# Kernel optimization log

Measured on AMD Instinct MI355X. Metric: run time of the kernel, lower is better.

Reference implementation:

```python
"""Interleaved hybrid decoder trunk: RWKV-7 time mixing and DeepSeek-style sparse attention
(lightning indexer + top-k gathered MLA/MQA attention with a shared T5 relative bias), each
followed by a causal depthwise-conv gated FFN, with DeepNorm post-LayerNorm residuals.

Input  x: (BATCH, SEQ, D_MODEL) float32.
Output   : (BATCH, SEQ, D_MODEL).
Layer i uses mixer (i mod 2): even layers RWKV-7, odd layers DSA. All mixing is causal.
"""
import math
import jax, jax.numpy as jnp
from jax import lax

D_MODEL = 1024
BATCH = 32
SEQ = 2048
DEPTH = 4

N_MIXERS = 2
RWKV_HEAD = 64
RWKV_HEADS = D_MODEL // RWKV_HEAD
DECAY_LORA = 64
AAA_LORA = 64
MV_LORA = 32
GATE_LORA = 160
GN_EPS = 64e-5
N_RWKV_BRANCHES = 6
ATT_HEADS = 16
QK_HEAD = 64
V_HEAD = 64
Q_LORA = 256
KV_LORA = 128
IDX_HEADS = 8
IDX_DIM = 64
TOPK_MAX = 256
Q_BLOCK = 128
DSA_IN = Q_LORA + KV_LORA + IDX_DIM + IDX_HEADS
REL_BUCKETS = 32
REL_MAX_DIST = 128
D_FF = 2816
CONV_W = 3
DN_ALPHA = (2 * DEPTH) ** 0.25
DN_BETA = (8 * DEPTH) ** -0.25
LN_EPS = 1e-5


def layer_norm(x, g, b, eps=LN_EPS):
    xf = x.astype(jnp.float32)
    mu = xf.mean(-1, keepdims=True)
    var = jnp.square(xf - mu).mean(-1, keepdims=True)
    return ((xf - mu) * lax.rsqrt(var + eps) * g + b).astype(x.dtype)


def rms_norm(x, g, eps=1e-6):
    xf = x.astype(jnp.float32)
    return (xf * lax.rsqrt(jnp.square(xf).mean(-1, keepdims=True) + eps) * g).astype(x.dtype)


def token_shift(x):
    return jnp.pad(x, ((0, 0), (1, 0), (0, 0)))[:, :-1]


def t5_bucket(dist):
    n = jnp.maximum(dist, 0)
    max_exact = REL_BUCKETS // 2
    nf = jnp.maximum(n, 1).astype(jnp.float32)
    large = max_exact + (jnp.log(nf / max_exact) / math.log(REL_MAX_DIST / max_exact)
                         * (REL_BUCKETS - max_exact)).astype(jnp.int32)
    large = jnp.minimum(large, REL_BUCKETS - 1)
    return jnp.where(n < max_exact, n, large)


def _wkv7_step(state, inp):
    r_t, w_t, k_t, v_t, a_t, b_t = inp
    sa = jnp.einsum('bhvk,bhk->bhv', state, a_t)
    state = (state * w_t[:, :, None, :] + sa[..., None] * b_t[:, :, None, :]
             + v_t[..., None] * k_t[:, :, None, :])
    y = jnp.einsum('bhvk,bhk->bhv', state, r_t)
    return state, y


def rwkv7_time_mix(x, v_first, vres, mix, w_rkv, w0, w1, w2, a0, a1, a2, g1, g2,
                   k_k, k_a, r_k, lnx_g, lnx_b, w_o):
    B, S, D = x.shape
    H, N = RWKV_HEADS, RWKV_HEAD
    f32 = jnp.float32
    xx = token_shift(x) - x
    xm = x[None] + xx[None] * mix[:, None, None, :]
    r, k, v = jnp.einsum('nbsd,nde->nbse', xm[:3], w_rkv)
    xv, xw, xa, xg = xm[2], xm[3], xm[4], xm[5]
    w_log = -jax.nn.softplus(-(w0 + jnp.tanh(xw @ w1) @ w2)) - 0.5
    decay = jnp.exp(-jnp.exp(w_log.astype(f32)))
    if vres is None:
        v_first = v
    else:
        v0, v1, v2 = vres
        v = v + (v_first - v) * jax.nn.sigmoid(v0 + (xv @ v1) @ v2)
    a = jax.nn.sigmoid(a0 + (xa @ a1) @ a2)
    g = jax.nn.sigmoid(xg @ g1) @ g2
    heads = lambda t: t.reshape(B, S, H, N)
    kk = heads(k * k_k).astype(f32)
    kk = kk / jnp.maximum(jnp.sqrt(jnp.sum(kk * kk, -1, keepdims=True)), 1e-12)
    k = k * (1 + (a - 1) * k_a)
    rh, kh, vh, ah = heads(r), heads(k), heads(v), heads(a)
    tm = lambda t: jnp.moveaxis(t.astype(f32), 1, 0)
    xs = (tm(rh), tm(heads(decay)), tm(kh), tm(vh), tm(-kk), tm(kk * ah.astype(f32)))
    state0 = jnp.zeros((B, H, N, N), f32)
    _, y = lax.scan(_wkv7_step, state0, xs)
    y = jnp.moveaxis(y, 0, 1)
    mu = y.mean(-1, keepdims=True)
    var = jnp.square(y - mu).mean(-1, keepdims=True)
    y = ((y - mu) * lax.rsqrt(var + GN_EPS)).reshape(B, S, D) * lnx_g + lnx_b
    bonus = jnp.sum(rh * kh * r_k, -1, keepdims=True) * vh
    y = (y.astype(x.dtype) + bonus.reshape(B, S, D)) * g
    return y @ w_o, v_first


def dsa_attention(x, w_in, q_norm_g, kv_norm_g, w_uq, w_uk, w_uv, w_qidx, kidx_g, kidx_b,
                  rel_bias, w_o):
    B, S, D = x.shape
    H = ATT_HEADS
    topk = min(TOPK_MAX, S // 4)
    h = x @ w_in
    c_q, c_kv, k_idx, w_idx = jnp.split(
        h, [Q_LORA, Q_LORA + KV_LORA, Q_LORA + KV_LORA + IDX_DIM], axis=-1)
    c_q = rms_norm(c_q, q_norm_g)
    c_kv = rms_norm(c_kv, kv_norm_g)
    q = (c_q @ w_uq).reshape(B, S, H, QK_HEAD)
    q_idx = (c_q @ w_qidx).reshape(B, S, IDX_HEADS, IDX_DIM)
    k_idx = layer_norm(k_idx, kidx_g, kidx_b)
    w_idx = w_idx * (IDX_HEADS ** -0.5 * IDX_DIM ** -0.5)
    nb = S // Q_BLOCK
    blk = lambda t: jnp.swapaxes(t.reshape((B, nb, Q_BLOCK) + t.shape[2:]), 0, 1)
    starts = jnp.arange(nb, dtype=jnp.int32) * Q_BLOCK
    key_pos = jnp.arange(S, dtype=jnp.int32)
    qk_scale = QK_HEAD ** -0.5

    def block(args):
        q_b, qi_b, wi_b, t0 = args
        t_pos = t0 + jnp.arange(Q_BLOCK, dtype=jnp.int32)
        s_idx = jnp.einsum('bthd,bsd->bths', qi_b, k_idx)
        score = jnp.einsum('bths,bth->bts', jax.nn.relu(s_idx), wi_b).astype(jnp.float32)
        causal = key_pos[None, :] <= t_pos[:, None]
        score = jnp.where(causal[None], score, -jnp.inf)
        _, sel = lax.top_k(score, topk)
        kv_sel = jax.vmap(lambda c, i: c[i])(c_kv, sel)
        q_abs = jnp.einsum('bthd,hdc->bthc', q_b, w_uk)
        logits = jnp.einsum('bthc,btkc->bhtk', q_abs, kv_sel).astype(jnp.float32) * qk_scale
        dist = t_pos[None, :, None] - sel
        bias = rel_bias[t5_bucket(dist)].astype(jnp.float32)
        logits = logits + jnp.moveaxis(bias, -1, 1)
        logits = jnp.where((dist >= 0)[:, None], logits, -jnp.inf)
        p = jax.nn.softmax(logits, axis=-1).astype(x.dtype)
        o_lat = jnp.einsum('bhtk,btkc->bthc', p, kv_sel)
        o = jnp.einsum('bthc,hcv->bthv', o_lat, w_uv)
        return o.reshape(B, Q_BLOCK, H * V_HEAD)

    o = lax.map(block, (blk(q), blk(q_idx), blk(w_idx), starts))
    o = jnp.swapaxes(o, 0, 1).reshape(B, S, H * V_HEAD)
    return o @ w_o


def conv_ffn(x, w_up, conv_w, conv_b, w_down):
    S = x.shape[1]
    u = x @ w_up
    up = jnp.pad(u, ((0, 0), (CONV_W - 1, 0), (0, 0)))
    u = sum(up[:, j:j + S] * conv_w[j] for j in range(CONV_W)) + conv_b
    gate, val = jnp.split(u, 2, axis=-1)
    return (jax.nn.silu(gate) * val) @ w_down


def setup_inputs(seed: int = 0) -> dict:
    key = jax.random.key(seed)
    ks = iter(jax.random.split(key, 64))
    f32 = jnp.float32
    n = lambda shape, scale: scale * jax.random.normal(next(ks), shape, f32)
    D, H, N = D_MODEL, RWKV_HEADS, RWKV_HEAD
    n_rwkv = (DEPTH + 1) // 2
    n_dsa = DEPTH // 2
    n_vres = max(n_rwkv - 1, 0)
    return {
        "x": n((BATCH, SEQ, D), 1.0),
        "ln_g": 1.0 + n((DEPTH, 2, D), 0.02),
        "ln_b": n((DEPTH, 2, D), 0.02),
        "rwkv_mix": jax.random.uniform(next(ks), (n_rwkv, N_RWKV_BRANCHES, D), f32),
        "rwkv_w_rkv": n((n_rwkv, 3, D, D), D ** -0.5),
        "rwkv_w0": -1.5 + n((n_rwkv, D), 1.0),
        "rwkv_w1": n((n_rwkv, D, DECAY_LORA), D ** -0.5),
        "rwkv_w2": n((n_rwkv, DECAY_LORA, D), 0.5 * DECAY_LORA ** -0.5),
        "rwkv_a0": n((n_rwkv, D), 0.1),
        "rwkv_a1": n((n_rwkv, D, AAA_LORA), D ** -0.5),
        "rwkv_a2": n((n_rwkv, AAA_LORA, D), 0.5 * AAA_LORA ** -0.5),
        "rwkv_v0": n((n_vres, D), 0.1),
        "rwkv_v1": n((n_vres, D, MV_LORA), D ** -0.5),
        "rwkv_v2": n((n_vres, MV_LORA, D), 0.5 * MV_LORA ** -0.5),
        "rwkv_g1": n((n_rwkv, D, GATE_LORA), D ** -0.5),
        "rwkv_g2": n((n_rwkv, GATE_LORA, D), GATE_LORA ** -0.5),
        "rwkv_k_k": 0.85 + n((n_rwkv, D), 0.05),
        "rwkv_k_a": 1.0 + n((n_rwkv, D), 0.05),
        "rwkv_r_k": n((n_rwkv, H, N), 0.1),
        "rwkv_lnx_g": 1.0 + n((n_rwkv, D), 0.02),
        "rwkv_lnx_b": n((n_rwkv, D), 0.02),
        "rwkv_w_o": n((n_rwkv, D, D), DN_BETA * D ** -0.5),
        "dsa_w_in": n((n_dsa, D, DSA_IN), D ** -0.5),
        "dsa_q_norm_g": 1.0 + n((n_dsa, Q_LORA), 0.02),
        "dsa_kv_norm_g": 1.0 + n((n_dsa, KV_LORA), 0.02),
        "dsa_w_uq": n((n_dsa, Q_LORA, ATT_HEADS * QK_HEAD), Q_LORA ** -0.5),
        "dsa_w_uk": n((n_dsa, ATT_HEADS, QK_HEAD, KV_LORA), KV_LORA ** -0.5),
        "dsa_w_uv": n((n_dsa, ATT_HEADS, KV_LORA, V_HEAD), KV_LORA ** -0.5),
        "dsa_w_qidx": n((n_dsa, Q_LORA, IDX_HEADS * IDX_DIM), Q_LORA ** -0.5),
        "dsa_kidx_g": 1.0 + n((n_dsa, IDX_DIM), 0.02),
        "dsa_kidx_b": n((n_dsa, IDX_DIM), 0.02),
        "dsa_w_o": n((n_dsa, ATT_HEADS * V_HEAD, D), DN_BETA * (ATT_HEADS * V_HEAD) ** -0.5),
        "rel_bias": n((REL_BUCKETS, ATT_HEADS), 0.5),
        "ffn_w_up": n((DEPTH, D, 2 * D_FF), D ** -0.5),
        "ffn_conv_w": n((DEPTH, CONV_W, 2 * D_FF), CONV_W ** -0.5),
        "ffn_conv_b": n((DEPTH, 2 * D_FF), 0.02),
        "ffn_w_down": n((DEPTH, D_FF, D), DN_BETA * D_FF ** -0.5),
    }


def reference(x, ln_g, ln_b, rwkv_mix, rwkv_w_rkv, rwkv_w0, rwkv_w1, rwkv_w2, rwkv_a0, rwkv_a1,
              rwkv_a2, rwkv_v0, rwkv_v1, rwkv_v2, rwkv_g1, rwkv_g2, rwkv_k_k, rwkv_k_a, rwkv_r_k,
              rwkv_lnx_g, rwkv_lnx_b, rwkv_w_o, dsa_w_in, dsa_q_norm_g, dsa_kv_norm_g, dsa_w_uq,
              dsa_w_uk, dsa_w_uv, dsa_w_qidx, dsa_kidx_g, dsa_kidx_b, dsa_w_o, rel_bias,
              ffn_w_up, ffn_conv_w, ffn_conv_b, ffn_w_down):
    v_first = None
    for i in range(DEPTH):
        j = i // N_MIXERS
        if i % N_MIXERS == 0:
            vres = None if j == 0 else (rwkv_v0[j - 1], rwkv_v1[j - 1], rwkv_v2[j - 1])
            h, v_first = rwkv7_time_mix(
                x, v_first, vres, rwkv_mix[j], rwkv_w_rkv[j], rwkv_w0[j], rwkv_w1[j], rwkv_w2[j],
                rwkv_a0[j], rwkv_a1[j], rwkv_a2[j], rwkv_g1[j], rwkv_g2[j], rwkv_k_k[j],
                rwkv_k_a[j], rwkv_r_k[j], rwkv_lnx_g[j], rwkv_lnx_b[j], rwkv_w_o[j])
        else:
            h = dsa_attention(
                x, dsa_w_in[j], dsa_q_norm_g[j], dsa_kv_norm_g[j], dsa_w_uq[j], dsa_w_uk[j],
                dsa_w_uv[j], dsa_w_qidx[j], dsa_kidx_g[j], dsa_kidx_b[j], rel_bias, dsa_w_o[j])
        x = layer_norm(DN_ALPHA * x + h, ln_g[i, 0], ln_b[i, 0])
        f = conv_ffn(x, ffn_w_up[i], ffn_conv_w[i], ffn_conv_b[i], ffn_w_down[i])
        x = layer_norm(DN_ALPHA * x + f, ln_g[i, 1], ln_b[i, 1])
    return x
```

## Files before the change

### kernel.hip

```cpp
#include <hip/hip_runtime.h>
#include <hip/hip_cooperative_groups.h>
#include <cstdio>
namespace cg = cooperative_groups;

constexpr int EXTRA_SYNC = 0;
#ifndef SINGLE_LAUNCH
#define SINGLE_LAUNCH 1
#endif

#define LAS __attribute__((address_space(3)))
typedef _Float16 h16;
typedef _Float16 h16x8 __attribute__((ext_vector_type(8)));
typedef _Float16 h16x4 __attribute__((ext_vector_type(4)));
typedef _Float16 h16x2 __attribute__((ext_vector_type(2)));
typedef float f32x4 __attribute__((ext_vector_type(4)));
typedef float f32x2 __attribute__((ext_vector_type(2)));
typedef unsigned u32x4 __attribute__((ext_vector_type(4)));
typedef unsigned u32x2 __attribute__((ext_vector_type(2)));

constexpr int DM = 1024, SEQ = 2048, NBATCH = 32, MTOK = NBATCH * SEQ;
constexpr int DFF = 2816;
constexpr size_t MiB = (size_t)1 << 20;
constexpr float DN_ALPHA = 1.6817928305074290f;
constexpr int LDS_BYTES = 147456;

constexpr size_t OFF_W = 0;
constexpr size_t OFF_X16 = 118 * MiB;
constexpr size_t OFF_VF = 247 * MiB;
constexpr size_t OFF_R = 375 * MiB;
constexpr size_t WS_NEED = 952 * MiB;
constexpr size_t R_R16 = OFF_R, R_K16 = OFF_R + 128 * MiB, R_V16 = OFF_R + 256 * MiB, R_G16 = OFF_R + 384 * MiB, R_HACT = OFF_R + 512 * MiB;
constexpr size_t F_U16 = OFF_R, F_ACT = OFF_R + 352 * MiB;
constexpr size_t D_HIN = OFF_R, D_O16 = OFF_R, D_QABS = OFF_R + 128 * MiB, D_QIDX = OFF_R + 384 * MiB, D_CQ = OFF_R + 448 * MiB,
                 D_CKV = OFF_R + 480 * MiB, D_CKVT = OFF_R + 496 * MiB, D_KIDX = OFF_R + 512 * MiB, D_WIDX = OFF_R + 520 * MiB, D_MASK = OFF_R + 522 * MiB;

struct Params {
    const float* in[37];
    unsigned char* ws;
    float* out;
    int ph_lo, ph_hi;
    unsigned char prog[64];
};

enum { K_PREP = 0, K_R1, K_R2, K_R3, K_R4, K_LN, K_F1, K_F2, K_F3, K_D1, K_D2, K_D3, K_D4, K_D5, K_D6, K_R0 };
enum { E_RPROJ = 0, E_LORA2, E_RESID, E_ST16, E_ST32, E_QPROJ };
// ... 151 lines not shown
                        if (u.pn < 8) *(u32x4*)((h16*)(ws + D_QABS) + (size_t)rowg * 2048 + col) = pack8(v0, v1);
                        else *(u32x4*)((h16*)(ws + D_QIDX) + (size_t)rowg * 512 + (col - 2048)) = pack8(v0, v1);
                    }
                }
            }
    }
};

__device__ __forceinline__ const char* a_tile(const Gemm& g, int pm, int pn) {
    if (g.amode == 1) { const int row = (pm + g.pm0) * BM; return (const char*)g.A + xrow(row) * 2048; }
    if (g.amode == 2) {
        const int gq = pn >> 2;
        const char* base = gq == 2 ? (const char*)g.A2 : (const char*)g.A + (size_t)gq * ((size_t)MTOK * 1024 * 2);
        return base + (size_t)pm * BM * 2048;
    }
    return (const char*)g.A + (size_t)pm * BM * g.lda * 2;
}

__device__ __forceinline__ void gemm_phase(LAS unsigned char* lds, const Gemm g, const StaticOrder& S, const Epi& E) {
    const int tid = opaque_tid(), wid = __builtin_amdgcn_readfirstlane(tid >> 6), lane = tid & 63, wr = wid >> 2, wc = wid & 3, fr = lane & 15, fq = lane >> 4;
    const int K = g.K, nt = K / BK;
    const bool shiftA = (g.amode == 1);
    unsigned voffA[2], voffB[2];
#pragma unroll
    for (int i = 0; i < 2; ++i) { int R, C; stage_rc(tid * 16 + i * 8192, R, C); const int Rb = (R & ~31) + perm32(R & 31);
        voffA[i] = (unsigned)(R * g.lda + C) * 2u; voffB[i] = (unsigned)(Rb * K + C) * 2u; }
    const size_t kstep = (size_t)(BK * 2);
    const size_t hstepA = (size_t)HALF * g.lda * 2;
    const size_t hstepB = (size_t)HALF * K * 2;
    const size_t tstepB = 2 * hstepB;
// ... 148 lines not shown
        *(u32x4*)(x16 + xrow(row) * 1024 + c8) = pack8(a, b);
    }
    for (size_t idx = gtid; idx < (size_t)NBATCH * 128; idx += nth) {
        const int b = (int)(idx >> 7), c8 = (int)(idx & 127) * 8;
        unsigned z = 0u; asm volatile("" : "+v"(z));
        *(u32x4*)(x16 + (size_t)b * 2049 * 1024 + c8) = (u32x4){z, z, z, z};
    }
    for (size_t idx = gtid; idx < (size_t)2 * 2048 * 256; idx += nth) {
        const int j = (int)(idx >> 19), rem = (int)(idx & 524287), n = rem >> 8, q = rem & 255, h = n >> 7, c = n & 127;
        const float* uq = p.in[25] + (size_t)j * 256 * 1024 + (size_t)q * 1024 + h * 64;
        const float* uk = p.in[26] + (size_t)j * 16 * 64 * 128 + (size_t)h * 64 * 128 + c;
        float s = 0.f;
        for (int d = 0; d < 64; ++d) s += uq[d] * uk[d * 128];
        w_dsa_q(p.ws, j)[(size_t)n * 256 + q] = (h16)(s * 0.18033688011112042f);
    }
    for (size_t idx = gtid; idx < (size_t)2 * 16 * 64 * 128; idx += nth) {
        const int j = (int)(idx >> 17), rem = (int)(idx & 131071), h = rem >> 13, n = (rem >> 7) & 63, k = rem & 127;
        w_dsa_uvt(p.ws, j)[(size_t)(h * 64 + n) * 128 + k] = (h16)p.in[27][(size_t)((j * 16 + h) * 128 + k) * 64 + n];
    }
    float* tile = (float*)smem;
    for (int id = 0; id < 42; ++id) {
        const TJob J = get_job(p, id);
        const int tk = J.ldd >> 6, tn = (J.N + 63) >> 6, ntile = tk * tn;
        for (int tix = blockIdx.x; tix < ntile; tix += gridDim.x) {
            const int k0 = (tix % tk) * 64, n0 = (tix / tk) * 64;
#pragma unroll
            for (int i = 0; i < 8; ++i) {
                const int k = i * 8 + (tid >> 6), n = tid & 63, kk = k0 + k, nn = n0 + n;
                float v = 0.f;
                if (nn < J.N && J.mode != 2) {
                    if (J.mode == 1) { const int ks = kk & 1023; const float mx = J.mix[ks]; v = J.src[(size_t)ks * J.ld + nn] * (kk < 1024 ? 1.0f - mx : mx); }
                    else if (kk >= J.koff && kk < J.koff + J.K) v = J.src[(size_t)(kk - J.koff) * J.ld + nn];
                }
// ... 323 lines not shown
    }
}

constexpr int ROWP = 2052;
__device__ __forceinline__ unsigned fkey(float x) {
    if (x == 0.0f) x = 0.0f;
    const unsigned u = __float_as_uint(x);
    return (u & 0x80000000u) ? ~u : (u | 0x80000000u);
}
__device__ __forceinline__ void dsa_index_phase(const Params& p, unsigned char* smem) {
    const int tid = opaque_tid(), wave = tid >> 6, lane = tid & 63, r = lane & 15, q = lane >> 4;
    float* SC = (float*)smem;
    const h16* qidx = (const h16*)(p.ws + D_QIDX);
    const h16* kidx = (const h16*)(p.ws + D_KIDX);
    const float* widx = (const float*)(p.ws + D_WIDX);
    unsigned* maskb = (unsigned*)(p.ws + D_MASK);
    for (int qi = blockIdx.x, it = 0; qi < MTOK / 16; qi += gridDim.x, ++it) {
        const int qt = (it & 1) ? ((qi & ~127) | (127 - (qi & 127))) : qi;
        const int row0 = qt * 16, b = row0 >> 11, t0 = row0 & 2047;
        const int nkt = (t0 >> 4) + 1;
        {
            h16x8 qf[8][2]; float wq[8];
#pragma unroll
            for (int h = 0; h < 8; ++h) {
#pragma unroll
                for (int kk = 0; kk < 2; ++kk) qf[h][kk] = *(const h16x8*)(qidx + (size_t)(row0 + r) * 512 + h * 64 + kk * 32 + q * 8);
                wq[h] = widx[(size_t)(row0 + r) * 8 + h];
            }
            for (int kt = wave; kt < nkt; kt += 16) {
                const bool two = (kt + 8 < nkt);
                const int s0 = kt * 16, s1 = two ? s0 + 128 : s0;
// ... 14 lines not shown
                *(f32x4*)(SC + r * ROWP + s0 + q * 4) = sc;
                if (two) *(f32x4*)(SC + r * ROWP + s1 + q * 4) = sd;
            }
        }
        __syncthreads();
        for (int qq = 0; qq < 2; ++qq) {
            const int ql = wave * 2 + qq, t = t0 + ql;
            const float* srow = SC + ql * ROWP;
            const int ni = (t >> 6) + 1;
            unsigned u[32];
#pragma unroll
            for (int i = 0; i < 32; ++i) {
                u[i] = 0u;
                if (i < ni) { const int s = i * 64 + lane; if (s <= t) u[i] = fkey(srow[s]); }
            }
            unsigned myw = 0u;
            if (t < 256) {
#pragma unroll
                for (int i = 0; i < 32; ++i) { const unsigned long long sm = __ballot(u[i] != 0u); if ((lane >> 1) == i) myw = (lane & 1) ? (unsigned)(sm >> 32) : (unsigned)sm; }
            } else {
                unsigned T = 0u;
                for (int bit = 31; bit >= 0; --bit) {
                    const unsigned cand = T | (1u << bit);
                    int c0 = 0, c1 = 0;
                    if (ni <= 16) {
#pragma unroll
                        for (int i = 0; i < 16; i += 2) { c0 += (u[i] >= cand) ? 1 : 0; c1 += (u[i + 1] >= cand) ? 1 : 0; }
                    } else {
#pragma unroll
                        for (int i = 0; i < 32; i += 2) { c0 += (u[i] >= cand) ? 1 : 0; c1 += (u[i + 1] >= cand) ? 1 : 0; }
                    }
                    int c = c0 + c1;
                    c += __builtin_amdgcn_update_dpp(0, c, 0xB1, 0xF, 0xF, true);
                    c += __builtin_amdgcn_update_dpp(0, c, 0x4E, 0xF, 0xF, true);
                    c += __builtin_amdgcn_update_dpp(0, c, 0x141, 0xF, 0xF, true);
                    c += __builtin_amdgcn_update_dpp(0, c, 0x140, 0xF, 0xF, true);
                    const int cnt = __builtin_amdgcn_readlane(c, 0) + __builtin_amdgcn_readlane(c, 16) + __builtin_amdgcn_readlane(c, 32) + __builtin_amdgcn_readlane(c, 48);
                    if (cnt >= 256) T = cand;
                }
                int cgt = 0;
#pragma unroll
                for (int i = 0; i < 32; ++i) if (i < ni) cgt += __popcll(__ballot(u[i] > T));
                const int need = 256 - cgt;
                int running = 0;
                const unsigned long long lt = (lane == 0) ? 0ull : (~0ull >> (64 - lane));
#pragma unroll
                for (int i = 0; i < 32; ++i) {
                    if (i < ni) {
                        const unsigned long long eq = __ballot(u[i] == T);
                        const int rank = running + __popcll(eq & lt);
                        const unsigned long long sm = __ballot(u[i] > T || (u[i] == T && rank < need));
                        running += __popcll(eq);
                        if ((lane >> 1) == i) myw = (lane & 1) ? (unsigned)(sm >> 32) : (unsigned)sm;
                    }
                }
            }
            maskb[(size_t)(row0 + ql) * 64 + lane] = myw;
        }
        __syncthreads();
    }
}

__device__ __forceinline__ float xmax_16_32(float x) {
    const unsigned u = __builtin_bit_cast(unsigned, x);
    auto r = __builtin_amdgcn_permlane16_swap(u, u, false, false);
    float m = fmaxf(__builtin_bit_cast(float, (unsigned)r[0]), __builtin_bit_cast(float, (unsigned)r[1]));
    const unsigned u2 = __builtin_bit_cast(unsigned, m);
    auto r2 = __builtin_amdgcn_permlane32_swap(u2, u2, false, false);
    return fmaxf(__builtin_bit_cast(float, (unsigned)r2[0]), __builtin_bit_cast(float, (unsigned)r2[1]));
}
__device__ __forceinline__ float xsum_16_32(float x) {
    const unsigned u = __builtin_bit_cast(unsigned, x);
    auto r = __builtin_amdgcn_permlane16_swap(u, u, false, false);
    float m = __builtin_bit_cast(float, (unsigned)r[0]) + __builtin_bit_cast(float, (unsigned)r[1]);
    const unsigned u2 = __builtin_bit_cast(unsigned, m);
    auto r2 = __builtin_amdgcn_permlane32_swap(u2, u2, false, false);
    return __builtin_bit_cast(float, (unsigned)r2[0]) + __builtin_bit_cast(float, (unsigned)r2[1]);
}
constexpr int AT_KROW = 272, AT_VROW = 144, AT_KBYTES = 64 * AT_KROW, AT_VBYTES = 128 * AT_VROW, AT_STAGE = AT_KBYTES + AT_VBYTES, AT_BL = 2 * AT_STAGE, AT_QL = AT_BL + 16 * 132 * 4;
static_assert(AT_QL + 65536 <= LDS_BYTES, "attention LDS");
__device__ __forceinline__ void dsa_attn_phase(const Params& p, int j, unsigned char* smem) {
    const int tid = opaque_tid(), wave = tid >> 6, lane = tid & 63, r = lane & 15, q = lane >> 4;
    float* BL = (float*)(smem + AT_BL);
    for (int idx = tid; idx < 16 * 129; idx += 512) {
        const int h = idx / 129, d = idx % 129;
        int bk = d;
        if (d >= 16) { bk = 16 + (int)(logf((float)d * (1.0f / 16.0f)) / 2.0794415416798357f * 16.0f); bk = bk > 31 ? 31 : bk; }
        BL[h * 132 + d] = p.in[32][bk * 16 + h] * 1.4426950408889634f;
    }
    __syncthreads();
    const h16* qabs = (const h16*)(p.ws + D_QABS);
    const h16* ckv = (const h16*)(p.ws + D_CKV);
    const h16* ckvt = (const h16*)(p.ws + D_CKVT);
    const unsigned* maskb = (const unsigned*)(p.ws + D_MASK);
    h16* o16 = (h16*)(p.ws + D_O16);
    const h16* wuvt = w_dsa_uvt(p.ws, j);
    const float NINF = -__builtin_inff();
    const int krow0 = tid >> 4, kcc = tid & 15, vrow0 = tid >> 3, vcc = tid & 7;
    for (int qi = blockIdx.x, it = 0; qi < MTOK / 16; qi += gridDim.x, ++it) {
        const int qt = (it & 1) ? ((qi & ~127) | (127 - (qi & 127))) : qi;
        const int row0 = qt * 16, b = row0 >> 11, t0 = row0 & 2047, nst = (t0 + 16 + 63) >> 6, tq = t0 + r;
        const h16* kg = ckv + (size_t)(b * 2048) * 128;
        const h16* vg = ckvt + (size_t)(b * 128) * 2048;
        u32x4 sk[2], sv[2];
#pragma unroll
        for (int i = 0; i < 2; ++i) {
            sk[i] = *(const u32x4*)(kg + (size_t)(krow0 + i * 32) * 128 + kcc * 8);
            sv[i] = *(const u32x4*)(vg + (size_t)(vrow0 + i * 64) * 2048 + vcc * 8);
        }
        unsigned char* QL = smem + AT_QL + wave * 8192 + lane * 16;
        {
            h16x8 qtmp[8];
#pragma unroll
            for (int f = 0; f < 8; ++f) qtmp[f] = *(const h16x8*)(qabs + (size_t)(row0 + r) * 2048 + (2 * wave + (f >> 2)) * 128 + (f & 3) * 32 + q * 8);
#pragma unroll
            for (int f = 0; f < 8; ++f) *(h16x8*)(QL + f * 1024) = qtmp[f];
        }
        f32x4 O[2][8];
#pragma unroll
        for (int hh = 0; hh < 2; ++hh)
#pragma unroll
            for (int dt = 0; dt < 8; ++dt) O[hh][dt] = (f32x4){0.f, 0.f, 0.f, 0.f};
        float mrun[2] = {NINF, NINF}, lrun[2] = {0.f, 0.f};
#pragma unroll
        for (int i = 0; i < 2; ++i) {
            *(u32x4*)(smem + (krow0 + i * 32) * AT_KROW + kcc * 16) = sk[i];
            *(u32x4*)(smem + AT_KBYTES + (vrow0 + i * 64) * AT_VROW + vcc * 16) = sv[i];
        }
        u32x2 mwn = *(const u32x2*)(maskb + (size_t)(row0 + r) * 64);
        __syncthreads();
        for (int st = 0; st < nst; ++st) {
            const int s0 = st * 64;
            const unsigned char* Kb = smem + (st & 1) * AT_STAGE;
            const unsigned char* Vb = Kb + AT_KBYTES;
            const u32x2 mw2 = mwn;
            if (st + 1 < nst) mwn = *(const u32x2*)(maskb + (size_t)(row0 + r) * 64 + st * 2 + 2);
            if (st + 1 < nst) {
#pragma unroll
                for (int i = 0; i < 2; ++i) {
                    sk[i] = *(const u32x4*)(kg + (size_t)(s0 + 64 + krow0 + i * 32) * 128 + kcc * 8);
                    sv[i] = *(const u32x4*)(vg + (size_t)(vrow0 + i * 64) * 2048 + s0 + 64 + vcc * 8);
                }
            }
#pragma nounroll
            for (int hf = 0; hf < 2; ++hf) {
                const unsigned mwq = (hf ? mw2.y : mw2.x) >> (q * 4);
                const bool far = (s0 + hf * 32 + 31 + 128 <= t0);
                f32x4 sc[2][2];
                {
                    h16x8 qf[2][4], kf[2][4];
#pragma unroll
                    for (int f = 0; f < 8; ++f) qf[f >> 2][f & 3] = *(const h16x8*)(QL + f * 1024);
#pragma unroll
                    for (int tt = 0; tt < 2; ++tt)
#pragma unroll
                        for (int kk = 0; kk < 4; ++kk) kf[tt][kk] = *(const h16x8*)(Kb + (hf * 32 + tt * 16 + r) * AT_KROW + kk * 64 + q * 16);
                    __builtin_amdgcn_sched_barrier(0);
#pragma unroll
                    for (int tt = 0; tt < 2; ++tt)
#pragma unroll
                        for (int hh = 0; hh < 2; ++hh) {
                            f32x4 acc = {0.f, 0.f, 0.f, 0.f};
#pragma unroll
                            for (int kk = 0; kk < 4; ++kk) acc = __builtin_amdgcn_mfma_f32_16x16x32_f16(kf[tt][kk], qf[hh][kk], acc, 0, 0, 0);
                            sc[hh][tt] = acc;
                        }
                    __builtin_amdgcn_sched_barrier(0);
                }
                h16x4 vlo[8], vhi[8];
#pragma unroll
                for (int dt = 0; dt < 4; ++dt) {
                    const unsigned char* vp = Vb + (dt * 16 + r) * AT_VROW + (hf * 32 + q * 4) * 2;
                    vlo[dt] = *(const h16x4*)vp; vhi[dt] = *(const h16x4*)(vp + 32);
                }
                __builtin_amdgcn_sched_barrier(0);
                h16x8 pf[2]; float alpha[2];
#pragma unroll
                for (int hh = 0; hh < 2; ++hh) {
                    const int h = 2 * wave + hh;
                    float x[8]; float mx = NINF;
                    if (far) {
                        const float cb = BL[h * 132 + 128];
#pragma unroll
                        for (int tt = 0; tt < 2; ++tt)
#pragma unroll
                            for (int jj = 0; jj < 4; ++jj) {
                                const float xv = ((mwq >> (tt * 16 + jj)) & 1u) ? sc[hh][tt][jj] + cb : NINF;
                                x[tt * 4 + jj] = xv; mx = fmaxf(mx, xv);
                            }
                    } else {
#pragma unroll
                        for (int tt = 0; tt < 2; ++tt)
#pragma unroll
                            for (int jj = 0; jj < 4; ++jj) {
                                const int kix = tt * 16 + q * 4 + jj;
                                int dist = tq - (s0 + hf * 32 + kix); dist = dist < 0 ? 0 : (dist > 128 ? 128 : dist);
                                const float v = sc[hh][tt][jj] + BL[h * 132 + dist];
                                const float xv = ((mwq >> (tt * 16 + jj)) & 1u) ? v : NINF;
                                x[tt * 4 + jj] = xv; mx = fmaxf(mx, xv);
                            }
                    }
                    mx = xmax_16_32(mx);
                    const float mnew = fmaxf(mrun[hh], mx);
                    const float mref = (mnew == NINF) ? 0.f : mnew;
                    alpha[hh] = __builtin_amdgcn_exp2f(mrun[hh] - mref);
                    mrun[hh] = mnew;
                    float ps = 0.f;
#pragma unroll
                    for (int i = 0; i < 8; ++i) { const float pv = __builtin_amdgcn_exp2f(x[i] - mref); ps += pv; pf[hh][i] = (h16)pv; }
                    lrun[hh] = lrun[hh] * alpha[hh] + ps;
                }
                __builtin_amdgcn_sched_barrier(0);
#pragma unroll
                for (int dt = 4; dt < 8; ++dt) {
                    const unsigned char* vp = Vb + (dt * 16 + r) * AT_VROW + (hf * 32 + q * 4) * 2;
                    vlo[dt] = *(const h16x4*)vp; vhi[dt] = *(const h16x4*)(vp + 32);
                }
                const bool resc = __ballot(alpha[0] != 1.0f || alpha[1] != 1.0f) != 0ull;
                if (resc) {
#pragma unroll
                    for (int dt = 0; dt < 8; ++dt) { O[0][dt] *= alpha[0]; O[1][dt] *= alpha[1]; }
                }
#pragma unroll
                for (int dt = 0; dt < 8; ++dt) {
                    const h16x8 vf = {vlo[dt][0], vlo[dt][1], vlo[dt][2], vlo[dt][3], vhi[dt][0], vhi[dt][1], vhi[dt][2], vhi[dt][3]};
#pragma unroll
                    for (int hh = 0; hh < 2; ++hh) O[hh][dt] = __builtin_amdgcn_mfma_f32_16x16x32_f16(vf, pf[hh], O[hh][dt], 0, 0, 0);
                }
                __builtin_amdgcn_sched_barrier(0);
            }
            if (st + 1 < nst) {
                unsigned char* Kn = smem + ((st + 1) & 1) * AT_STAGE;
#pragma unroll
                for (int i = 0; i < 2; ++i) {
                    *(u32x4*)(Kn + (krow0 + i * 32) * AT_KROW + kcc * 16) = sk[i];
                    *(u32x4*)(Kn + AT_KBYTES + (vrow0 + i * 64) * AT_VROW + vcc * 16) = sv[i];
                }
            }
            __syncthreads();
        }
#pragma unroll
        for (int hh = 0; hh < 2; ++hh) {
            const int h = 2 * wave + hh;
            const float lt = xsum_16_32(lrun[hh]);
            const float inv = 1.0f / lt;
            h16x8 b8[4];
#pragma unroll
            for (int kk = 0; kk < 4; ++kk)
#pragma unroll
                for (int i = 0; i < 4; ++i) { b8[kk][i] = (h16)(O[hh][2 * kk][i] * inv); b8[kk][4 + i] = (h16)(O[hh][2 * kk + 1][i] * inv); }
#pragma unroll
            for (int vp2 = 0; vp2 < 2; ++vp2) {
                h16x4 alo[2][4], ahi[2][4];
#pragma unroll
                for (int v2 = 0; v2 < 2; ++v2)
#pragma unroll
                    for (int kk = 0; kk < 4; ++kk) {
                        const h16* ap = wuvt + (size_t)(h * 64 + (vp2 * 2 + v2) * 16 + r) * 128 + kk * 32 + q * 4;
                        alo[v2][kk] = *(const h16x4*)ap; ahi[v2][kk] = *(const h16x4*)(ap + 16);
                    }
                __builtin_amdgcn_sched_barrier(0);
#pragma unroll
                for (int v2 = 0; v2 < 2; ++v2) {
                    const int vt = vp2 * 2 + v2;
                    f32x4 acc = {0.f, 0.f, 0.f, 0.f};
#pragma unroll
                    for (int kk = 0; kk < 4; ++kk) {
                        const h16x8 a8 = {alo[v2][kk][0], alo[v2][kk][1], alo[v2][kk][2], alo[v2][kk][3], ahi[v2][kk][0], ahi[v2][kk][1], ahi[v2][kk][2], ahi[v2][kk][3]};
                        acc = __builtin_amdgcn_mfma_f32_16x16x32_f16(a8, b8[kk], acc, 0, 0, 0);
                    }
                    u32x2 w; w.x = pk2(acc[0], acc[1]); w.y = pk2(acc[2], acc[3]);
                    *(u32x2*)(o16 + (size_t)(row0 + r) * 1024 + h * 64 + vt * 16 + q * 4) = w;
                }
                __builtin_amdgcn_sched_barrier(0);
            }
            __builtin_amdgcn_sched_barrier(0);
        }
    }
    __syncthreads();
}

constexpr size_t OFF_BAR = 951 * MiB;
__device__ __forceinline__ void grid_bar(unsigned* ctr, unsigned& target, unsigned nblk) {
    asm volatile("s_waitcnt vmcnt(0) lgkmcnt(0)" ::: "memory");
    __syncthreads();
    target += nblk;
    if (threadIdx.x == 0) {
        __builtin_amdgcn_fence(__ATOMIC_RELEASE, "agent");
        asm volatile("s_waitcnt vmcnt(0)" ::: "memory");
        __hip_atomic_fetch_add(ctr, 1u, __ATOMIC_RELAXED, __HIP_MEMORY_SCOPE_AGENT);
        while (__hip_atomic_load(ctr, __ATOMIC_RELAXED, __HIP_MEMORY_SCOPE_AGENT) < target) __builtin_amdgcn_s_sleep(1);
        __builtin_amdgcn_fence(__ATOMIC_ACQUIRE, "agent");
// ... 27 lines not shown
                if (gi == 0) { g.A = (const h16*)p.out; g.A2 = (const h16*)(ws + R_G16); g.Bt = w_rwkv_big(ws, j); g.N = 3072; g.amode = 2; }
                else { g.Bt = w_rwkv_l1(ws, j); g.N = 512; g.K = 2048; g.amode = 1; E.pnoff = 12; }
            } else if (kind == K_R2) {
                g.A = (const h16*)(ws + R_HACT); g.Bt = w_rwkv_l2(ws, j); g.N = (j == 0) ? 3072 : 4096; g.K = 384; g.lda = 384; E.mode = E_LORA2;
            } else if (kind == K_R4) {
                g.A = (const h16*)(ws + (j == 0 ? R_V16 : OFF_VF)); g.Bt = w_rwkv_o(ws, j);
            } else if (kind == K_F1) {
                g.Bt = w_ffn_up(ws, L); g.M = MTOK / 2; g.N = 5632; g.amode = 1; g.pm0 = sub * 128; E.mode = E_ST16;
            } else if (kind == K_F3) {
                g.A = (const h16*)(ws + F_ACT); g.Bt = w_ffn_dn(ws, L); g.M = MTOK / 2; g.K = 2816; g.lda = 2816; E.pm0 = sub * 128;
            } else if (kind == K_D1) {
                g.Bt = w_dsa_in(ws, j); g.N = 512; g.amode = 1; E.mode = E_ST32;
            } else if (kind == K_D3) {
                g.A = (const h16*)(ws + D_CQ); g.Bt = w_dsa_q(ws, j); g.N = 2560; g.K = 256; g.lda = 256; E.mode = E_QPROJ;
            } else {
                g.A = (const h16*)(ws + D_O16); g.Bt = w_dsa_o(ws, j);
            }
            pg8::StaticOrder S; S.init(g.M, g.N, (int)gridDim.x, (int)blockIdx.x);
#ifndef NO_GEMM
            pg8::gemm_phase((LAS unsigned char*)smem, g, S, E);
#endif
            }
        } else if (kind == K_PREP) {
#ifndef NO_PREP
            prep_phase(p, smem);
#endif
        } else if (kind == K_R0) {
            mix_phase(p, j);
        } else if (kind == K_R3) {
#ifndef NO_SCAN
            scan_phase(p, j, smem);
// ... 70 lines not shown
```

Before: 17.53 ms.

## Gather top-k keys per query row and fold value up-projection into output weights

The indexer now emits a compact list of up to 256 selected key positions per row instead of a bitmask. The attention phase gathers only those latent KV rows into per-wave LDS tiles, with transposed LDS reads for the V operand. This replaces scanning every causal key block under a mask. The per-head value up-projection is folded into the output projection by precomputing a combined W_uv·W_o matrix, so attention writes 2048-wide latent outputs split across two buffers and the final GEMM runs with K=2048. That doubles the output GEMM's K dimension and uses extra workspace plus part of the output buffer as scratch.

```diff
diff --git a/kernel.hip b/kernel.hip
--- a/kernel.hip
+++ b/kernel.hip
@@ -28,7 +28,8 @@
 constexpr size_t OFF_X16 = 118 * MiB;
 constexpr size_t OFF_VF = 247 * MiB;
 constexpr size_t OFF_R = 375 * MiB;
-constexpr size_t WS_NEED = 952 * MiB;
+constexpr size_t WS_NEED = 960 * MiB;
+constexpr size_t OFF_WOV = 952 * MiB;
 constexpr size_t R_R16 = OFF_R, R_K16 = OFF_R + 128 * MiB, R_V16 = OFF_R + 256 * MiB, R_G16 = OFF_R + 384 * MiB, R_HACT = OFF_R + 512 * MiB;
 constexpr size_t F_U16 = OFF_R, F_ACT = OFF_R + 352 * MiB;
 constexpr size_t D_HIN = OFF_R, D_O16 = OFF_R, D_QABS = OFF_R + 128 * MiB, D_QIDX = OFF_R + 384 * MiB, D_CQ = OFF_R + 448 * MiB,
@@ -210,6 +211,7 @@
         const char* base = gq == 2 ? (const char*)g.A2 : (const char*)g.A + (size_t)gq * ((size_t)MTOK * 1024 * 2);
         return base + (size_t)pm * BM * 2048;
     }
+    if (g.amode == 3) return (pm < 128 ? (const char*)g.A + (size_t)pm * BM * 4096 : (const char*)g.A2 + (size_t)(pm - 128) * BM * 4096);
     return (const char*)g.A + (size_t)pm * BM * g.lda * 2;
 }
 
@@ -388,9 +390,14 @@
         for (int d = 0; d < 64; ++d) s += uq[d] * uk[d * 128];
         w_dsa_q(p.ws, j)[(size_t)n * 256 + q] = (h16)(s * 0.18033688011112042f);
     }
-    for (size_t idx = gtid; idx < (size_t)2 * 16 * 64 * 128; idx += nth) {
-        const int j = (int)(idx >> 17), rem = (int)(idx & 131071), h = rem >> 13, n = (rem >> 7) & 63, k = rem & 127;
-        w_dsa_uvt(p.ws, j)[(size_t)(h * 64 + n) * 128 + k] = (h16)p.in[27][(size_t)((j * 16 + h) * 128 + k) * 64 + n];
+    for (size_t idx = gtid; idx < (size_t)2 * 2048 * 1024; idx += nth) {
+        const int j = (int)(idx >> 21), rem = (int)(idx & 2097151), k = rem >> 10, n = rem & 1023, h = k >> 7, c = k & 127;
+        const float* uv = p.in[27] + (size_t)((j * 16 + h) * 128 + c) * 64;
+        const float* wo = p.in[31] + (size_t)j * 1048576 + (size_t)(h * 64) * 1024 + n;
+        float acc = 0.f;
+#pragma unroll 8
+        for (int v = 0; v < 64; ++v) acc += uv[v] * wo[(size_t)v * 1024];
+        ((h16*)(p.ws + OFF_WOV))[(size_t)j * 2097152 + (size_t)n * 2048 + k] = (h16)acc;
     }
     float* tile = (float*)smem;
     for (int id = 0; id < 42; ++id) {
@@ -744,7 +751,7 @@
     const h16* qidx = (const h16*)(p.ws + D_QIDX);
     const h16* kidx = (const h16*)(p.ws + D_KIDX);
     const float* widx = (const float*)(p.ws + D_WIDX);
-    unsigned* maskb = (unsigned*)(p.ws + D_MASK);
+    unsigned short* selout = (unsigned short*)(p.ws + D_MASK);
     for (int qi = blockIdx.x, it = 0; qi < MTOK / 16; qi += gridDim.x, ++it) {
         const int qt = (it & 1) ? ((qi & ~127) | (127 - (qi & 127))) : qi;
         const int row0 = qt * 16, b = row0 >> 11, t0 = row0 & 2047;
@@ -789,10 +796,10 @@
                 u[i] = 0u;
                 if (i < ni) { const int s = i * 64 + lane; if (s <= t) u[i] = fkey(srow[s]); }
             }
-            unsigned myw = 0u;
+            unsigned short* selrow = selout + (size_t)(row0 + ql) * 256;
             if (t < 256) {
 #pragma unroll
-                for (int i = 0; i < 32; ++i) { const unsigned long long sm = __ballot(u[i] != 0u); if ((lane >> 1) == i) myw = (lane & 1) ? (unsigned)(sm >> 32) : (unsigned)sm; }
+                for (int i = 0; i < 4; ++i) { const int pp = i * 64 + lane; selrow[pp] = (unsigned short)(pp <= t ? pp : 0xFFFF); }
             } else {
                 unsigned T = 0u;
                 for (int bit = 31; bit >= 0; --bit) {
@@ -817,20 +824,21 @@
 #pragma unroll
                 for (int i = 0; i < 32; ++i) if (i < ni) cgt += __popcll(__ballot(u[i] > T));
                 const int need = 256 - cgt;
-                int running = 0;
+                int running = 0, outpos = 0;
                 const unsigned long long lt = (lane == 0) ? 0ull : (~0ull >> (64 - lane));
 #pragma unroll
                 for (int i = 0; i < 32; ++i) {
                     if (i < ni) {
                         const unsigned long long eq = __ballot(u[i] == T);
                         const int rank = running + __popcll(eq & lt);
-                        const unsigned long long sm = __ballot(u[i] > T || (u[i] == T && rank < need));
+                        const bool sel = u[i] > T || (u[i] == T && rank < need);
+                        const unsigned long long sm = __ballot(sel);
                         running += __popcll(eq);
-                        if ((lane >> 1) == i) myw = (lane & 1) ? (unsigned)(sm >> 32) : (unsigned)sm;
+                        if (sel) selrow[outpos + __popcll(sm & lt)] = (unsigned short)(i * 64 + lane);
+                        outpos += __popcll(sm);
                     }
                 }
             }
-            maskb[(size_t)(row0 + ql) * 64 + lane] = myw;
         }
         __syncthreads();
     }
@@ -852,11 +860,13 @@
     auto r2 = __builtin_amdgcn_permlane32_swap(u2, u2, false, false);
     return __builtin_bit_cast(float, (unsigned)r2[0]) + __builtin_bit_cast(float, (unsigned)r2[1]);
 }
-constexpr int AT_KROW = 272, AT_VROW = 144, AT_KBYTES = 64 * AT_KROW, AT_VBYTES = 128 * AT_VROW, AT_STAGE = AT_KBYTES + AT_VBYTES, AT_BL = 2 * AT_STAGE, AT_QL = AT_BL + 16 * 132 * 4;
-static_assert(AT_QL + 65536 <= LDS_BYTES, "attention LDS");
+typedef __fp16 fp16x4_t __attribute__((__vector_size__(4 * sizeof(__fp16))));
+__device__ __forceinline__ unsigned off_b(unsigned row, unsigned ch) { return 256u * row + 16u * (ch ^ (((row & 3) << 2) | ((row >> 2) & 3))); }
+constexpr int SA_TILE = 8192, SA_BL = 8 * 2 * SA_TILE;
+static_assert(SA_BL + 16 * 132 * 4 <= LDS_BYTES, "sparse attention LDS");
 __device__ __forceinline__ void dsa_attn_phase(const Params& p, int j, unsigned char* smem) {
     const int tid = opaque_tid(), wave = tid >> 6, lane = tid & 63, r = lane & 15, q = lane >> 4;
-    float* BL = (float*)(smem + AT_BL);
+    float* BL = (float*)(smem + SA_BL);
     for (int idx = tid; idx < 16 * 129; idx += 512) {
         const int h = idx / 129, d = idx % 129;
         int bk = d;
@@ -866,191 +876,102 @@
     __syncthreads();
     const h16* qabs = (const h16*)(p.ws + D_QABS);
     const h16* ckv = (const h16*)(p.ws + D_CKV);
-    const h16* ckvt = (const h16*)(p.ws + D_CKVT);
-    const unsigned* maskb = (const unsigned*)(p.ws + D_MASK);
-    h16* o16 = (h16*)(p.ws + D_O16);
-    const h16* wuvt = w_dsa_uvt(p.ws, j);
+    const unsigned short* sel = (const unsigned short*)(p.ws + D_MASK);
+    h16* olatA = (h16*)(p.ws + D_HIN);
+    h16* olatB = (h16*)p.out + (size_t)MTOK * 1024;
+    unsigned char* tile0 = smem + wave * (2 * SA_TILE);
     const float NINF = -__builtin_inff();
-    const int krow0 = tid >> 4, kcc = tid & 15, vrow0 = tid >> 3, vcc = tid & 7;
-    for (int qi = blockIdx.x, it = 0; qi < MTOK / 16; qi += gridDim.x, ++it) {
-        const int qt = (it & 1) ? ((qi & ~127) | (127 - (qi & 127))) : qi;
-        const int row0 = qt * 16, b = row0 >> 11, t0 = row0 & 2047, nst = (t0 + 16 + 63) >> 6, tq = t0 + r;
+    unsigned wofs[8], kofs[2][4], vofs[8][2];
+#pragma unroll
+    for (int i = 0; i < 8; ++i) wofs[i] = off_b(8 * q + i, r);
+#pragma unroll
+    for (int tt = 0; tt < 2; ++tt)
+#pragma unroll
+        for (int kk = 0; kk < 4; ++kk) kofs[tt][kk] = off_b(8 * (r >> 2) + 4 * tt + (r & 3), 4 * kk + q);
+#pragma unroll
+    for (int c = 0; c < 8; ++c)
+#pragma unroll
+        for (int t2 = 0; t2 < 2; ++t2) vofs[c][t2] = off_b(8 * q + 4 * t2 + (r >> 2), 2 * c + ((lane & 3) >> 1)) + 8 * (lane & 1);
+    for (int row = blockIdx.x * 8 + wave; row < MTOK; row += gridDim.x * 8) {
+        const int b = row >> 11, t = row & 2047;
+        const int nvalid = t + 1 < 256 ? t + 1 : 256, ng = (nvalid + 31) >> 5;
         const h16* kg = ckv + (size_t)(b * 2048) * 128;
-        const h16* vg = ckvt + (size_t)(b * 128) * 2048;
-        u32x4 sk[2], sv[2];
-#pragma unroll
-        for (int i = 0; i < 2; ++i) {
-            sk[i] = *(const u32x4*)(kg + (size_t)(krow0 + i * 32) * 128 + kcc * 8);
-            sv[i] = *(const u32x4*)(vg + (size_t)(vrow0 + i * 64) * 2048 + vcc * 8);
-        }
-        unsigned char* QL = smem + AT_QL + wave * 8192 + lane * 16;
-        {
-            h16x8 qtmp[8];
-#pragma unroll
-            for (int f = 0; f < 8; ++f) qtmp[f] = *(const h16x8*)(qabs + (size_t)(row0 + r) * 2048 + (2 * wave + (f >> 2)) * 128 + (f & 3) * 32 + q * 8);
-#pragma unroll
-            for (int f = 0; f < 8; ++f) *(h16x8*)(QL + f * 1024) = qtmp[f];
-        }
-        f32x4 O[2][8];
-#pragma unroll
-        for (int hh = 0; hh < 2; ++hh)
-#pragma unroll
-            for (int dt = 0; dt < 8; ++dt) O[hh][dt] = (f32x4){0.f, 0.f, 0.f, 0.f};
-        float mrun[2] = {NINF, NINF}, lrun[2] = {0.f, 0.f};
-#pragma unroll
-        for (int i = 0; i < 2; ++i) {
-            *(u32x4*)(smem + (krow0 + i * 32) * AT_KROW + kcc * 16) = sk[i];
-            *(u32x4*)(smem + AT_KBYTES + (vrow0 + i * 64) * AT_VROW + vcc * 16) = sv[i];
-        }
-        u32x2 mwn = *(const u32x2*)(maskb + (size_t)(row0 + r) * 64);
-        __syncthreads();
-        for (int st = 0; st < nst; ++st) {
-            const int s0 = st * 64;
-            const unsigned char* Kb = smem + (st & 1) * AT_STAGE;
-            const unsigned char* Vb = Kb + AT_KBYTES;
-            const u32x2 mw2 = mwn;
-            if (st + 1 < nst) mwn = *(const u32x2*)(maskb + (size_t)(row0 + r) * 64 + st * 2 + 2);
-            if (st + 1 < nst) {
-#pragma unroll
-                for (int i = 0; i < 2; ++i) {
-                    sk[i] = *(const u32x4*)(kg + (size_t)(s0 + 64 + krow0 + i * 32) * 128 + kcc * 8);
-                    sv[i] = *(const u32x4*)(vg + (size_t)(vrow0 + i * 64) * 2048 + s0 + 64 + vcc * 8);
-                }
-            }
-#pragma nounroll
-            for (int hf = 0; hf < 2; ++hf) {
-                const unsigned mwq = (hf ? mw2.y : mw2.x) >> (q * 4);
-                const bool far = (s0 + hf * 32 + 31 + 128 <= t0);
-                f32x4 sc[2][2];
-                {
-                    h16x8 qf[2][4], kf[2][4];
-#pragma unroll
-                    for (int f = 0; f < 8; ++f) qf[f >> 2][f & 3] = *(const h16x8*)(QL + f * 1024);
-#pragma unroll
-                    for (int tt = 0; tt < 2; ++tt)
-#pragma unroll
-                        for (int kk = 0; kk < 4; ++kk) kf[tt][kk] = *(const h16x8*)(Kb + (hf * 32 + tt * 16 + r) * AT_KROW + kk * 64 + q * 16);
-                    __builtin_amdgcn_sched_barrier(0);
-#pragma unroll
-                    for (int tt = 0; tt < 2; ++tt)
-#pragma unroll
-                        for (int hh = 0; hh < 2; ++hh) {
-                            f32x4 acc = {0.f, 0.f, 0.f, 0.f};
-#pragma unroll
-                            for (int kk = 0; kk < 4; ++kk) acc = __builtin_amdgcn_mfma_f32_16x16x32_f16(kf[tt][kk], qf[hh][kk], acc, 0, 0, 0);
-                            sc[hh][tt] = acc;
-                        }
-                    __builtin_amdgcn_sched_barrier(0);
-                }
-                h16x4 vlo[8], vhi[8];
-#pragma unroll
-                for (int dt = 0; dt < 4; ++dt) {
-                    const unsigned char* vp = Vb + (dt * 16 + r) * AT_VROW + (hf * 32 + q * 4) * 2;
-                    vlo[dt] = *(const h16x4*)vp; vhi[dt] = *(const h16x4*)(vp + 32);
-                }
-                __builtin_amdgcn_sched_barrier(0);
-                h16x8 pf[2]; float alpha[2];
-#pragma unroll
-                for (int hh = 0; hh < 2; ++hh) {
-                    const int h = 2 * wave + hh;
-                    float x[8]; float mx = NINF;
-                    if (far) {
-                        const float cb = BL[h * 132 + 128];
-#pragma unroll
-                        for (int tt = 0; tt < 2; ++tt)
-#pragma unroll
-                            for (int jj = 0; jj < 4; ++jj) {
-                                const float xv = ((mwq >> (tt * 16 + jj)) & 1u) ? sc[hh][tt][jj] + cb : NINF;
-                                x[tt * 4 + jj] = xv; mx = fmaxf(mx, xv);
-                            }
-                    } else {
-#pragma unroll
-                        for (int tt = 0; tt < 2; ++tt)
-#pragma unroll
-                            for (int jj = 0; jj < 4; ++jj) {
-                                const int kix = tt * 16 + q * 4 + jj;
-                                int dist = tq - (s0 + hf * 32 + kix); dist = dist < 0 ? 0 : (dist > 128 ? 128 : dist);
-                                const float v = sc[hh][tt][jj] + BL[h * 132 + dist];
-                                const float xv = ((mwq >> (tt * 16 + jj)) & 1u) ? v : NINF;
-                                x[tt * 4 + jj] = xv; mx = fmaxf(mx, xv);
-                            }
-                    }
-                    mx = xmax_16_32(mx);
-                    const float mnew = fmaxf(mrun[hh], mx);
-                    const float mref = (mnew == NINF) ? 0.f : mnew;
-                    alpha[hh] = __builtin_amdgcn_exp2f(mrun[hh] - mref);
-                    mrun[hh] = mnew;
-                    float ps = 0.f;
-#pragma unroll
-                    for (int i = 0; i < 8; ++i) { const float pv = __builtin_amdgcn_exp2f(x[i] - mref); ps += pv; pf[hh][i] = (h16)pv; }
-                    lrun[hh] = lrun[hh] * alpha[hh] + ps;
-                }
-                __builtin_amdgcn_sched_barrier(0);
-#pragma unroll
-                for (int dt = 4; dt < 8; ++dt) {
-                    const unsigned char* vp = Vb + (dt * 16 + r) * AT_VROW + (hf * 32 + q * 4) * 2;
-                    vlo[dt] = *(const h16x4*)vp; vhi[dt] = *(const h16x4*)(vp + 32);
-                }
-                const bool resc = __ballot(alpha[0] != 1.0f || alpha[1] != 1.0f) != 0ull;
-                if (resc) {
-#pragma unroll
-                    for (int dt = 0; dt < 8; ++dt) { O[0][dt] *= alpha[0]; O[1][dt] *= alpha[1]; }
-                }
-#pragma unroll
-                for (int dt = 0; dt < 8; ++dt) {
-                    const h16x8 vf = {vlo[dt][0], vlo[dt][1], vlo[dt][2], vlo[dt][3], vhi[dt][0], vhi[dt][1], vhi[dt][2], vhi[dt][3]};
-#pragma unroll
-                    for (int hh = 0; hh < 2; ++hh) O[hh][dt] = __builtin_amdgcn_mfma_f32_16x16x32_f16(vf, pf[hh], O[hh][dt], 0, 0, 0);
-                }
-                __builtin_amdgcn_sched_barrier(0);
-            }
-            if (st + 1 < nst) {
-                unsigned char* Kn = smem + ((st + 1) & 1) * AT_STAGE;
-#pragma unroll
-                for (int i = 0; i < 2; ++i) {
-                    *(u32x4*)(Kn + (krow0 + i * 32) * AT_KROW + kcc * 16) = sk[i];
-                    *(u32x4*)(Kn + AT_KBYTES + (vrow0 + i * 64) * AT_VROW + vcc * 16) = sv[i];
-                }
-            }
-            __syncthreads();
-        }
-#pragma unroll
-        for (int hh = 0; hh < 2; ++hh) {
-            const int h = 2 * wave + hh;
-            const float lt = xsum_16_32(lrun[hh]);
-            const float inv = 1.0f / lt;
-            h16x8 b8[4];
-#pragma unroll
-            for (int kk = 0; kk < 4; ++kk)
-#pragma unroll
-                for (int i = 0; i < 4; ++i) { b8[kk][i] = (h16)(O[hh][2 * kk][i] * inv); b8[kk][4 + i] = (h16)(O[hh][2 * kk + 1][i] * inv); }
-#pragma unroll
-            for (int vp2 = 0; vp2 < 2; ++vp2) {
-                h16x4 alo[2][4], ahi[2][4];
-#pragma unroll
-                for (int v2 = 0; v2 < 2; ++v2)
-#pragma unroll
-                    for (int kk = 0; kk < 4; ++kk) {
-                        const h16* ap = wuvt + (size_t)(h * 64 + (vp2 * 2 + v2) * 16 + r) * 128 + kk * 32 + q * 4;
-                        alo[v2][kk] = *(const h16x4*)ap; ahi[v2][kk] = *(const h16x4*)(ap + 16);
-                    }
-                __builtin_amdgcn_sched_barrier(0);
-#pragma unroll
-                for (int v2 = 0; v2 < 2; ++v2) {
-                    const int vt = vp2 * 2 + v2;
-                    f32x4 acc = {0.f, 0.f, 0.f, 0.f};
-#pragma unroll
-                    for (int kk = 0; kk < 4; ++kk) {
-                        const h16x8 a8 = {alo[v2][kk][0], alo[v2][kk][1], alo[v2][kk][2], alo[v2][kk][3], ahi[v2][kk][0], ahi[v2][kk][1], ahi[v2][kk][2], ahi[v2][kk][3]};
-                        acc = __builtin_amdgcn_mfma_f32_16x16x32_f16(a8, b8[kk], acc, 0, 0, 0);
-                    }
-                    u32x2 w; w.x = pk2(acc[0], acc[1]); w.y = pk2(acc[2], acc[3]);
-                    *(u32x2*)(o16 + (size_t)(row0 + r) * 1024 + h * 64 + vt * 16 + q * 4) = w;
-                }
-                __builtin_amdgcn_sched_barrier(0);
-            }
-            __builtin_amdgcn_sched_barrier(0);
-        }
+        const unsigned short* srow = sel + (size_t)row * 256;
+        h16x8 qf[4];
+#pragma unroll
+        for (int kk = 0; kk < 4; ++kk) qf[kk] = *(const h16x8*)(qabs + (size_t)row * 2048 + r * 128 + kk * 32 + q * 8);
+        f32x4 O[8];
+#pragma unroll
+        for (int dt = 0; dt < 8; ++dt) O[dt] = (f32x4){0.f, 0.f, 0.f, 0.f};
+        float mrun = NINF, lrun = 0.f;
+        u32x4 selv = *(const u32x4*)(srow + 8 * q);
+        u32x4 gr[8];
+#pragma unroll
+        for (int i = 0; i < 8; ++i) {
+            unsigned sidx = (selv[i >> 1] >> ((i & 1) * 16)) & 0xFFFFu; sidx = sidx == 0xFFFFu ? 0u : sidx;
+            gr[i] = *(const u32x4*)(kg + (size_t)sidx * 128 + r * 8);
+        }
+        for (int g = 0; g < ng; ++g) {
+            unsigned char* tile = tile0 + (g & 1) * SA_TILE;
+            const u32x4 selc = selv;
+#pragma unroll
+            for (int i = 0; i < 8; ++i) *(u32x4*)(tile + wofs[i]) = gr[i];
+            if (g + 1 < ng) {
+                selv = *(const u32x4*)(srow + (g + 1) * 32 + 8 * q);
+#pragma unroll
+                for (int i = 0; i < 8; ++i) {
+                    unsigned sidx = (selv[i >> 1] >> ((i & 1) * 16)) & 0xFFFFu; sidx = sidx == 0xFFFFu ? 0u : sidx;
+                    gr[i] = *(const u32x4*)(kg + (size_t)sidx * 128 + r * 8);
+                }
+            }
+            asm volatile("s_waitcnt lgkmcnt(0)" ::: "memory");
+            f32x4 sc[2];
+#pragma unroll
+            for (int tt = 0; tt < 2; ++tt) {
+                f32x4 acc = {0.f, 0.f, 0.f, 0.f};
+#pragma unroll
+                for (int kk = 0; kk < 4; ++kk) {
+                    const h16x8 kf = *(const h16x8*)(tile + kofs[tt][kk]);
+                    acc = __builtin_amdgcn_mfma_f32_16x16x32_f16(kf, qf[kk], acc, 0, 0, 0);
+                }
+                sc[tt] = acc;
+            }
+            float x[8]; float mx = NINF;
+#pragma unroll
+            for (int i = 0; i < 8; ++i) {
+                const unsigned sidx = (selc[i >> 1] >> ((i & 1) * 16)) & 0xFFFFu;
+                int dist = t - (int)sidx; dist = dist < 0 ? 0 : (dist > 128 ? 128 : dist);
+                const float v = sc[i >> 2][i & 3] + BL[r * 132 + dist];
+                const float xv = (sidx != 0xFFFFu) ? v : NINF;
+                x[i] = xv; mx = fmaxf(mx, xv);
+            }
+            mx = xmax_16_32(mx);
+            const float mnew = fmaxf(mrun, mx);
+            const float mref = (mnew == NINF) ? 0.f : mnew;
+            const float alpha = __builtin_amdgcn_exp2f(mrun - mref);
+            mrun = mnew;
+            float ps = 0.f; h16x8 pf;
+#pragma unroll
+            for (int i = 0; i < 8; ++i) { const float pv = __builtin_amdgcn_exp2f(x[i] - mref); ps += pv; pf[i] = (h16)pv; }
+            lrun = lrun * alpha + ps;
+#pragma unroll
+            for (int dt = 0; dt < 8; ++dt) {
+                const fp16x4_t lo = __builtin_amdgcn_ds_read_tr16_b64_v4f16((LAS fp16x4_t*)(tile + vofs[dt][0]));
+                const fp16x4_t hi = __builtin_amdgcn_ds_read_tr16_b64_v4f16((LAS fp16x4_t*)(tile + vofs[dt][1]));
+                const h16x4 l4 = __builtin_bit_cast(h16x4, lo), h4 = __builtin_bit_cast(h16x4, hi);
+                const h16x8 vf = {l4[0], l4[1], l4[2], l4[3], h4[0], h4[1], h4[2], h4[3]};
+                O[dt] *= alpha;
+                O[dt] = __builtin_amdgcn_mfma_f32_16x16x32_f16(vf, pf, O[dt], 0, 0, 0);
+            }
+        }
+        const float inv = 1.0f / xsum_16_32(lrun);
+        h16* op = (row < MTOK / 2 ? olatA + (size_t)row * 2048 : olatB + (size_t)(row - MTOK / 2) * 2048) + r * 128 + q * 4;
+#pragma unroll
+        for (int dt = 0; dt < 8; ++dt) {
+            u32x2 w; w.x = pk2(O[dt][0] * inv, O[dt][1] * inv); w.y = pk2(O[dt][2] * inv, O[dt][3] * inv);
+            *(u32x2*)(op + dt * 16) = w;
+        }
+        asm volatile("s_waitcnt lgkmcnt(0)" ::: "memory");
     }
     __syncthreads();
 }
@@ -1108,7 +1029,7 @@
             } else if (kind == K_D3) {
                 g.A = (const h16*)(ws + D_CQ); g.Bt = w_dsa_q(ws, j); g.N = 2560; g.K = 256; g.lda = 256; E.mode = E_QPROJ;
             } else {
-                g.A = (const h16*)(ws + D_O16); g.Bt = w_dsa_o(ws, j);
+                g.A = (const h16*)(ws + D_HIN); g.A2 = (const h16*)p.out + (size_t)MTOK * 1024; g.Bt = (const h16*)(ws + OFF_WOV) + (size_t)j * 2097152; g.K = 2048; g.lda = 2048; g.amode = 3;
             }
             pg8::StaticOrder S; S.init(g.M, g.N, (int)gridDim.x, (int)blockIdx.x);
 #ifndef NO_GEMM
```

After: 17.25 ms. About the same (-1.6%).
